# Optimization experiments

Hardware: AMD Instinct MI355X
Metric: run time of the kernel (lower is better)

The kernel has to match this reference:

```python
import jax
import jax.numpy as jnp
from jax import lax

D_MODEL = 2048
BATCH = 2
SEQ = 4096
DEPTH = 4
DEC_BATCH = 16
DEC_SEQ = 32
PAST_LEN = 1024

CHUNK = 64
N_MIXERS = 3
N_A = (DEPTH + 2) // 3
N_B = (DEPTH + 1) // 3
N_C = DEPTH // 3
D_FF = 4 * D_MODEL
H_A = 16
DH_A = D_MODEL // H_A
LEFT_CHUNKS = 8
REL_CLIP = 128
H_B = 16
KV_B = 4
DH_B = D_MODEL // H_B
H_IDX = 16
D_IDX = 64
TOPK_MAX = 256
Q_BLOCK = 128
B_SIZES = (H_B * DH_B, KV_B * DH_B, KV_B * DH_B, H_IDX * D_IDX, D_IDX, H_IDX)
B_IN_DIM = sum(B_SIZES)
HK_C = 16
HV_C = 32
DK_C = 128
DV_C = 128
CONV_W = 4
C_QK_DIM = HK_C * DK_C
C_V_DIM = HV_C * DV_C
C_CONV_DIM = 2 * C_QK_DIM + C_V_DIM
C_IN_DIM = C_CONV_DIM + C_V_DIM + 2 * HV_C
ALPHA = (2.0 * DEPTH) ** 0.25
BETA_INIT = (8.0 * DEPTH) ** -0.25
LN_EPS = 1e-5
RMS_EPS = 1e-6


def _split(y, sizes):
    out, off = [], 0
    for s in sizes:
        out.append(y[..., off:off + s])
        off += s
    return out


def _layer_norm(x, g, b):
    xf = x.astype(jnp.float32)
    mu = jnp.mean(xf, axis=-1, keepdims=True)
    var = jnp.mean(jnp.square(xf - mu), axis=-1, keepdims=True)
    return ((xf - mu) * lax.rsqrt(var + LN_EPS)).astype(x.dtype) * g + b


def _sq_relu_mlp(x, w1, w2):
    h = jax.nn.relu(x @ w1)
    return (h * h) @ w2


def _band_attention(q, k, v, q_pos, k_pos, rel_bias):
    s = jnp.einsum('bqhd,bkhd->bhqk', q, k, preferred_element_type=jnp.float32) * (DH_A ** -0.5)
    rel = jnp.clip(q_pos[:, None] - k_pos[None, :], -REL_CLIP, REL_CLIP) + REL_CLIP
    s = s + rel_bias[:, rel].astype(jnp.float32)[None]
    q_chunk = q_pos // CHUNK
    k_chunk = k_pos // CHUNK
    visible = ((k_pos[None, :] >= 0)
               & (k_chunk[None, :] <= q_chunk[:, None])
               & (k_chunk[None, :] >= q_chunk[:, None] - LEFT_CHUNKS))
    s = jnp.where(visible[None, None], s, -jnp.inf)
    p = jax.nn.softmax(s, axis=-1)
    return jnp.einsum('bhqk,bkhd->bqhd', p.astype(v.dtype), v)


def _a_project(x, w_in):
    B, T, _ = x.shape
    q, k, v = _split(x @ w_in, (D_MODEL, D_MODEL, D_MODEL))
    return (q.reshape(B, T, H_A, DH_A), k.reshape(B, T, H_A, DH_A), v.reshape(B, T, H_A, DH_A))


def _mixer_a_prompt(x, w_in, rel_bias, w_out):
    B, T, _ = x.shape
    q, k, v = _a_project(x, w_in)
    pad = LEFT_CHUNKS * CHUNK
    band = pad + CHUNK
    kp = jnp.pad(k, ((0, 0), (pad, 0), (0, 0), (0, 0)))
    vp = jnp.pad(v, ((0, 0), (pad, 0), (0, 0), (0, 0)))

    def one_chunk(c):
        start = c * CHUNK
        q_c = lax.dynamic_slice_in_dim(q, start, CHUNK, axis=1)
        k_c = lax.dynamic_slice_in_dim(kp, start, band, axis=1)
        v_c = lax.dynamic_slice_in_dim(vp, start, band, axis=1)
        q_pos = start + jnp.arange(CHUNK)
        k_pos = start - pad + jnp.arange(band)
        return _band_attention(q_c, k_c, v_c, q_pos, k_pos, rel_bias)

    o = lax.map(one_chunk, jnp.arange(T // CHUNK))
    o = jnp.moveaxis(o, 0, 1).reshape(B, T, D_MODEL)
    keep = min(pad, T)
    return o @ w_out, k[:, T - keep:], v[:, T - keep:]


def _mixer_a_sample(x, k_cache, v_cache, w_in, rel_bias, w_out):
    B, S, _ = x.shape
    past = k_cache.shape[1]
    q, k, v = _a_project(x, w_in)
    kk = jnp.concatenate([k_cache, k], axis=1)
    vv = jnp.concatenate([v_cache, v], axis=1)
    q_pos = PAST_LEN + jnp.arange(S)
    k_pos = PAST_LEN - past + jnp.arange(past + S)
    o = _band_attention(q, kk, vv, q_pos, k_pos, rel_bias)
    return o.reshape(B, S, D_MODEL) @ w_out, k, v


def _b_project(x, w_in):
    B, T, _ = x.shape
    q, k, v, qi, ki, wi = _split(x @ w_in, B_SIZES)
    return (q.reshape(B, T, H_B, DH_B), k.reshape(B, T, KV_B, DH_B), v.reshape(B, T, KV_B, DH_B),
            qi.reshape(B, T, H_IDX, D_IDX), ki, wi)


def _dsa_attend(q, qi, wi, q_pos, k_all, v_all, ki_all, n_sel):
    B, Tq = q.shape[0], q.shape[1]
    L = k_all.shape[1]
    k_pos = jnp.arange(L)
    logits = jnp.einsum('bqhd,bsd->bqhs', qi, ki_all, preferred_element_type=jnp.float32) * (D_IDX ** -0.5)
    score = jnp.einsum('bqh,bqhs->bqs', wi.astype(jnp.float32) * (H_IDX ** -0.5), jax.nn.relu(logits))
    admissible = (k_pos[None, :] // CHUNK) <= (q_pos[:, None] // CHUNK)
    score = jnp.where(admissible[None], score, -jnp.inf)
    top_val, top_idx = lax.top_k(score, n_sel)
    sel_ok = jnp.isfinite(top_val)
    gather = jax.vmap(lambda rows, idx: rows[idx])
    k_sel = gather(k_all, top_idx)
    v_sel = gather(v_all, top_idx)
    qg = q.reshape(B, Tq, KV_B, H_B // KV_B, DH_B)
    s = jnp.einsum('bqhgd,bqshd->bqhgs', qg, k_sel, preferred_element_type=jnp.float32) * (DH_B ** -0.5)
    s = jnp.where(sel_ok[:, :, None, None, :], s, -jnp.inf)
    p = jax.nn.softmax(s, axis=-1)
    o = jnp.einsum('bqhgs,bqshd->bqhgd', p.astype(v_sel.dtype), v_sel)
    return o.reshape(B, Tq, H_B * DH_B)


def _mixer_b_prompt(x, w_in, w_out):
    B, T, _ = x.shape
    q, k, v, qi, ki, wi = _b_project(x, w_in)
    n_sel = min(TOPK_MAX, T // 4)

    def one_block(c):
        start = c * Q_BLOCK
        sl = lambda a: lax.dynamic_slice_in_dim(a, start, Q_BLOCK, axis=1)
        return _dsa_attend(sl(q), sl(qi), sl(wi), start + jnp.arange(Q_BLOCK), k, v, ki, n_sel)

    o = lax.map(one_block, jnp.arange(T // Q_BLOCK))
    o = jnp.moveaxis(o, 0, 1).reshape(B, T, D_MODEL)
    return o @ w_out, k, v, ki


def _mixer_b_sample(x, k_cache, v_cache, ki_cache, w_in, w_out):
    B, S, _ = x.shape
    q, k, v, qi, ki, wi = _b_project(x, w_in)
    kk = jnp.concatenate([k_cache, k], axis=1)
    vv = jnp.concatenate([v_cache, v], axis=1)
    kki = jnp.concatenate([ki_cache, ki], axis=1)
    n_sel = min(TOPK_MAX, kk.shape[1] // 4)
    o = _dsa_attend(q, qi, wi, PAST_LEN + jnp.arange(S), kk, vv, kki, n_sel)
    return o @ w_out, k, v, ki


def _causal_conv_silu(u, buf, w):
    T = u.shape[1]
    ext = jnp.concatenate([buf, u], axis=1)
    out = ext[:, 0:T] * w[0]
    for j in range(1, CONV_W):
        out = out + ext[:, j:j + T] * w[j]
    return jax.nn.silu(out), ext[:, ext.shape[1] - (CONV_W - 1):]


def _l2norm(a):
    af = a.astype(jnp.float32)
    return af * lax.rsqrt(jnp.sum(af * af, axis=-1, keepdims=True) + RMS_EPS)


def _gated_delta_rule(q, k, v, g, beta, s0):
    B, T, H, DK = q.shape
    DV = v.shape[-1]
    C = min(CHUNK, T)
    n = T // C

    def chunks(a):
        return jnp.moveaxis(a.reshape((B, n, C) + a.shape[2:]), 1, 0)

    incl = jnp.tril(jnp.ones((C, C), dtype=bool))
    strict = jnp.tril(jnp.ones((C, C), dtype=bool), k=-1)

    def step(S, blk):
        qc, kc, vc, gc, bc = blk
        qh = qc.transpose(0, 2, 1, 3)
        kh = kc.transpose(0, 2, 1, 3)
        vh = vc.transpose(0, 2, 1, 3)
        G = jnp.cumsum(gc.transpose(0, 2, 1), axis=-1)
        bh = bc.transpose(0, 2, 1)[..., None]
        diff = G[..., :, None] - G[..., None, :]
        d_incl = jnp.exp(jnp.where(incl, diff, -jnp.inf))
        d_strict = jnp.where(strict, d_incl, 0.0)
        kb = kh * bh
        m = jnp.einsum('bhid,bhjd->bhij', kb, kh) * d_strict
        rhs = jnp.concatenate([vh * bh, kb * jnp.exp(G)[..., None]], axis=-1)
        sol = lax.linalg.triangular_solve(m + jnp.eye(C, dtype=m.dtype), rhs,
                                          left_side=True, lower=True, unit_diagonal=True)
        u = sol[..., :DV] - sol[..., DV:] @ S
        o = (qh * jnp.exp(G)[..., None]) @ S + (jnp.einsum('bhid,bhjd->bhij', qh, kh) * d_incl) @ u
        g_last = G[..., -1:]
        S = S * jnp.exp(g_last)[..., None] + jnp.einsum(
            'bhcd,bhce->bhde', kh * jnp.exp(g_last - G)[..., None], u)
        return S, o.transpose(0, 2, 1, 3)

    S, o = lax.scan(step, s0, (chunks(q), chunks(k), chunks(v), chunks(g), chunks(beta)))
    return jnp.moveaxis(o, 0, 1).reshape(B, T, H, DV), S


def _mixer_c(x, conv_buf, s0, w_in, conv_w, a_log, dt_bias, norm_w, w_out):
    B, T, _ = x.shape
    qkv, z, b_raw, a_raw = _split(x @ w_in, (C_CONV_DIM, C_V_DIM, HV_C, HV_C))
    qkv, new_buf = _causal_conv_silu(qkv, conv_buf, conv_w)
    q, k, v = _split(qkv, (C_QK_DIM, C_QK_DIM, C_V_DIM))
    rep = HV_C // HK_C
    q = jnp.repeat(_l2norm(q.reshape(B, T, HK_C, DK_C)) * (DK_C ** -0.5), rep, axis=2)
    k = jnp.repeat(_l2norm(k.reshape(B, T, HK_C, DK_C)), rep, axis=2)
    v = v.reshape(B, T, HV_C, DV_C).astype(jnp.float32)
    beta = jax.nn.sigmoid(b_raw.astype(jnp.float32))
    g = -jnp.exp(a_log.astype(jnp.float32)) * jax.nn.softplus(a_raw.astype(jnp.float32) + dt_bias.astype(jnp.float32))
    o, s_new = _gated_delta_rule(q, k, v, g, beta, s0.astype(jnp.float32))
    o = o * lax.rsqrt(jnp.mean(o * o, axis=-1, keepdims=True) + RMS_EPS) * norm_w.astype(jnp.float32)
    o = o * jax.nn.silu(z.reshape(B, T, HV_C, DV_C).astype(jnp.float32))
    return o.astype(x.dtype).reshape(B, T, C_V_DIM) @ w_out, new_buf, s_new


def setup_inputs(seed: int = 0) -> dict:
    key = jax.random.key(seed)
    ks = jax.random.split(key, 26)
    f32 = jnp.float32

    def nrm(i, shape, scale):
        return scale * jax.random.normal(ks[i], shape, f32)

    a_band = min(LEFT_CHUNKS * CHUNK, PAST_LEN)
    return {
        'x_prompt': nrm(0, (BATCH, SEQ, D_MODEL), 1.0),
        'x_sample': nrm(1, (DEC_BATCH, DEC_SEQ, D_MODEL), 1.0),
        'cache_a_k': nrm(2, (N_A, DEC_BATCH, a_band, H_A, DH_A), 1.0),
        'cache_a_v': nrm(3, (N_A, DEC_BATCH, a_band, H_A, DH_A), 1.0),
        'cache_b_k': nrm(4, (N_B, DEC_BATCH, PAST_LEN, KV_B, DH_B), 1.0),
        'cache_b_v': nrm(5, (N_B, DEC_BATCH, PAST_LEN, KV_B, DH_B), 1.0),
        'cache_b_kidx': nrm(6, (N_B, DEC_BATCH, PAST_LEN, D_IDX), 1.0),
        'state_c_conv': nrm(7, (N_C, DEC_BATCH, CONV_W - 1, C_CONV_DIM), 1.0),
        'state_c_ssm': nrm(8, (N_C, DEC_BATCH, HV_C, DK_C, DV_C), 0.1),
        'a_w_in': nrm(9, (N_A, D_MODEL, 3 * D_MODEL), D_MODEL ** -0.5),
# ... rest of the reference not shown
```

## Files before the change

kernel.hip:

```cpp
#include <hip/hip_runtime.h>
#include <cstdio>
#include <cstdint>
namespace pg8 {
#define PG8_LAS __attribute__((address_space(3)))
typedef unsigned short bf16_t;
typedef short bf16x8 __attribute__((ext_vector_type(8)));
typedef float f32x4 __attribute__((ext_vector_type(4)));
typedef unsigned u32x4 __attribute__((ext_vector_type(4)));
constexpr int BM = 256, BK = 64, HALF = 128, HTB = HALF * BK * 2  , STAGE_BYTES = 8 * HTB, NXCD = 8, WGM = 8;

__host__ __device__ __forceinline__ int lds_byte(int r, int c) { const int st = (r >> 4) * 2 + (c >> 5), rr = r & 15, cc = c & 31, ob = rr * 64 + cc * 2; return st * 1024 + (ob ^ (((ob >> 9) & 1) << 5)); }
__host__ __device__ __forceinline__ void stage_rc(int b, int& R, int& C) { const int st = b / 1024, sb = b % 1024, swz = sb ^ (((sb >> 9) & 1) << 5); R = (st >> 1) * 16 + swz / 64; C = (st & 1) * 32 + (swz % 64) / 2; }
__host__ __device__ __forceinline__ int perm32(int rho) { const int n = rho >> 4, i = rho & 15; return 8 * (i >> 2) + 4 * n + (i & 3); }

struct Unit { int pm, pn, k0, nt, ks; };
struct Gemm { const bf16_t* A; const bf16_t* Bt; int M, N, K; };

struct StaticOrder {
    int nM, nN, nwg, G, c, Kt;
    __host__ __device__ void init(int M, int N, int G_, int c_, int K_) { nM = M / BM; nN = N / BM; nwg = nM * nN; G = G_; c = c_; Kt = K_ / BK; }
    __host__ __device__ bool next(int i, Unit& u) const {
        const long L = (long)i * G + c; if (L >= nwg) return false;
        int wgid = (int)L; { const int q = nwg / NXCD, r = nwg % NXCD, xcd = wgid % NXCD, off = wgid / NXCD; wgid = (xcd < r ? xcd * (q + 1) : r * (q + 1) + (xcd - r) * q) + off; }
        const int nig = WGM * nN, gid = wgid / nig, fm = gid * WGM, gsz = (nM - fm) < WGM ? (nM - fm) : WGM;
// ... 423 lines not shown
  __syncthreads();
#undef SLOAD
#undef SWRITE
#undef SWAIT
#undef RESC
}

struct MaskAPrompt {
  const float* bias;
  int qc, kc0, qoff;
  __device__ __forceinline__ void apply(f32x16& p0, f32x16& p1, int j, int r32, int hi) const {
    const int dc = qc - (kc0 + j);
    if (dc < 0 || dc > 8) {
#pragma unroll
      for (int r = 0; r < 16; ++r) { p0[r] = -INFINITY; p1[r] = -INFINITY; }
    } else if (dc >= 3) { const float b = bias[256];
#pragma unroll
      for (int r = 0; r < 16; ++r) { p0[r] += b; p1[r] += b; }
    } else { int base = dc * 64 + qoff + r32 + 128; asm volatile("" : "+v"(base));
#pragma unroll
      for (int r = 0; r < 16; ++r) { const int i0 = base - crow(r, hi), i1 = i0 - 32;
        p0[r] += bias[min(max(i0, 0), 256)]; p1[r] += bias[min(max(i1, 0), 256)]; }
    }
  }
};
struct MaskASample {
  const float* bias;
  __device__ __forceinline__ void apply(f32x16& p0, f32x16& p1, int j, int r32, int hi) const {
    int base = 512 + r32 + 128 - 64 * j; asm volatile("" : "+v"(base));
#pragma unroll
    for (int r = 0; r < 16; ++r) { const int k0 = crow(r, hi), i0 = base - k0, i1 = i0 - 32;
      p0[r] = (64 * j + k0 < 544) ? p0[r] + bias[min(max(i0, 0), 256)] : -INFINITY;
      p1[r] = (64 * j + 32 + k0 < 544) ? p1[r] + bias[min(max(i1, 0), 256)] : -INFINITY; }
  }
};
struct MaskBits {
  const unsigned* mrow;
  __device__ __forceinline__ void apply(f32x16& p0, f32x16& p1, int j, int r32, int hi) const {
    const unsigned w0 = mrow[2 * j], w1 = mrow[2 * j + 1];
#pragma unroll
    for (int r = 0; r < 16; ++r) { const int k0 = crow(r, hi);
      p0[r] = ((w0 >> k0) & 1u) ? p0[r] : -INFINITY; p1[r] = ((w1 >> k0) & 1u) ? p1[r] : -INFINITY; }
  }
};
#undef KSWZ
#undef SBAR
}

struct Args { const float* in[N_IN]; float* out; unsigned char* ws; int ph_lo, ph_hi; };
typedef const __attribute__((address_space(4))) Args* KArgs;
__device__ __forceinline__ KArgs kargs() { KArgs k = (KArgs)__builtin_amdgcn_kernarg_segment_ptr(); asm volatile("" : "+s"(k)); return k; }
struct Frame {
    LAS unsigned char* lds;
    int tid, lane, wave, G, vcu;
};
__device__ __forceinline__ Frame relaunder(Frame F) { int l = __builtin_amdgcn_mbcnt_hi(~0u, __builtin_amdgcn_mbcnt_lo(~0u, 0u)); asm volatile("" : "+v"(l)); F.lane = l; F.tid = F.wave * 64 + l; return F; }
__device__ __forceinline__ int launder_s(int x) { asm volatile("" : "+s"(x)); return x; }
#ifndef EXP_WJ
#define EXP_WJ j
#endif
#ifndef EXP_S0MUL
#define EXP_S0MUL
#endif
#ifndef PROBE_SCALE
#define PROBE_SCALE 1.0f
#endif

__device__ __forceinline__ void transpose_item(const float* __restrict__ W, int K, int N, bf16* __restrict__ WT, LAS float* scr, int item, int nblk, int lane) {
    const int kb = item / nblk, nb = item - kb * nblk, k0 = 64 * kb, n0 = 32 * nb;
    const int kr = lane >> 3, nq = (lane & 7) * 4; const bool ok = n0 + nq < N;
    f32x4 v[8];
#pragma unroll
    for (int i = 0; i < 8; ++i) v[i] = ok ? *(const f32x4*)(W + (size_t)(k0 + 8 * i + kr) * N + n0 + nq) : (f32x4){0.f, 0.f, 0.f, 0.f};
#pragma unroll
    for (int i = 0; i < 8; ++i) { LAS float* d = scr + (8 * i + kr) * 33 + nq; d[0] = v[i][0]; d[1] = v[i][1]; d[2] = v[i][2]; d[3] = v[i][3]; }
    LDS_WAIT(); asm volatile("" ::: "memory");
    const int c = lane & 7;
#pragma unroll
    for (int j = 0; j < 4; ++j) { const int nn = (lane >> 3) + 8 * j; const LAS float* s = scr + (8 * c) * 33 + nn;
        v4u o; o.x = pk2(s[0 * 33], s[1 * 33]); o.y = pk2(s[2 * 33], s[3 * 33]); o.z = pk2(s[4 * 33], s[5 * 33]); o.w = pk2(s[6 * 33], s[7 * 33]);
        *(v4u*)(WT + (size_t)(n0 + nn) * K + k0 + 8 * c) = o; }
    LDS_WAIT(); asm volatile("" ::: "memory");
}
__device__ __forceinline__ void transpose_item2(const float* __restrict__ W, int K, int N, bf16* __restrict__ WT, LAS float* scr, int item, int nblk, int lane) {
    const int kb = item / nblk, nb = item - kb * nblk, k0 = 64 * kb, n0 = 32 * nb;
    const int kr = lane >> 3, nq = (lane & 7) * 4; const bool ok0 = n0 + nq < N, ok1 = n0 + 32 + nq < N;
    f32x4 v[2][8];
#pragma unroll
    for (int i = 0; i < 8; ++i) { const float* src = W + (size_t)(k0 + 8 * i + kr) * N + n0 + nq;
        v[0][i] = ok0 ? *(const f32x4*)src : (f32x4){0.f, 0.f, 0.f, 0.f}; v[1][i] = ok1 ? *(const f32x4*)(src + 32) : (f32x4){0.f, 0.f, 0.f, 0.f}; }
#pragma unroll
    for (int hh = 0; hh < 2; ++hh)
#pragma unroll
        for (int i = 0; i < 8; ++i) { LAS float* d = scr + hh * 2112 + (8 * i + kr) * 33 + nq; d[0] = v[hh][i][0]; d[1] = v[hh][i][1]; d[2] = v[hh][i][2]; d[3] = v[hh][i][3]; }
    LDS_WAIT(); asm volatile("" ::: "memory");
    const int c = lane & 7;
#pragma unroll
    for (int hh = 0; hh < 2; ++hh)
#pragma unroll
        for (int j = 0; j < 4; ++j) { const int nn = (lane >> 3) + 8 * j; const LAS float* sp = scr + hh * 2112 + (8 * c) * 33 + nn;
            v4u o; o.x = pk2(sp[0 * 33], sp[1 * 33]); o.y = pk2(sp[2 * 33], sp[3 * 33]); o.z = pk2(sp[4 * 33], sp[5 * 33]); o.w = pk2(sp[6 * 33], sp[7 * 33]);
            *(v4u*)(WT + (size_t)(n0 + 32 * hh + nn) * K + k0 + 8 * c) = o; }
    LDS_WAIT(); asm volatile("" ::: "memory");
}
__device__ __forceinline__ void cvt_rows(const Frame& F0, const float* __restrict__ src, bf16* __restrict__ dst, size_t n8) {
    const Frame F = relaunder(F0);
    for (size_t i = (size_t)blockIdx.x * NTHR + F.tid; i < n8; i += (size_t)F.G * NTHR) {
        const f32x4 a = *(const f32x4*)(src + i * 8), b = *(const f32x4*)(src + i * 8 + 4); store8_bf16(dst + i * 8, a, b); }
}
__device__ __forceinline__ void copy_f32(const Frame& F0, const float* __restrict__ src, float* __restrict__ dst, size_t n4) {
    const Frame F = relaunder(F0);
    for (size_t i = (size_t)blockIdx.x * NTHR + F.tid; i < n4; i += (size_t)F.G * NTHR) *(f32x4*)(dst + i * 4) = *(const f32x4*)(src + i * 4);
}
__device__ __forceinline__ void cat_rows(const Frame& F0, const float* __restrict__ src, bf16* __restrict__ dst, int nb, int rows, int w, int dst_rows, int zero_lo) {
    const Frame F = relaunder(F0);
    const int w8 = w / 8; const size_t per_b = (size_t)rows * w8, n = per_b * nb;
    for (size_t i = (size_t)blockIdx.x * NTHR + F.tid; i < n; i += (size_t)F.G * NTHR) {
        const size_t b = i / per_b, r = i - b * per_b;
        const f32x4 x = *(const f32x4*)(src + i * 8), y = *(const f32x4*)(src + i * 8 + 4); store8_bf16(dst + (b * dst_rows) * w + r * 8, x, y); }
    const size_t zper = (size_t)(dst_rows - zero_lo) * w8, zn = zper * nb;
    unsigned z0 = 0u; asm volatile("" : "+v"(z0)); const v4u zz = {z0, z0, z0, z0};
    for (size_t i = (size_t)blockIdx.x * NTHR + F.tid; i < zn; i += (size_t)F.G * NTHR) {
        const size_t b = i / zper, r = i - b * zper; *(v4u*)(dst + (b * dst_rows + zero_lo) * w + r * 8) = zz; }
}

template <bool DEFERRED> __device__ __forceinline__ void convert_weights(const Frame& F, KArgs a, const int gw, const int NGW) {
    LAS float* scr = (LAS float*)(F.lds + F.wave * 18432);
    unsigned char* ws = a->ws;
    constexpr int I_AIN = 32 * 192, I_AOUT = 32 * 64, I_BIN = 32 * (B_NP / 32), I_BOUT = 32 * 64, I_CIN = 32 * (C_NP / 32), I_COUT = 64 * 64, I_M1 = 32 * 256, I_M2 = 128 * 64;
    if constexpr (!DEFERRED) {
        constexpr int NITEMS = I_AIN + I_AOUT + I_BIN + I_BOUT + I_CIN + 2 * I_M1 + 2 * I_M2;
        for (int it = 2 * gw; it < NITEMS; it += 2 * NGW) {
            int r = it;
            if (r < I_AIN) { transpose_item2(a->in[I_AWIN], DM, A_N, (bf16*)(ws + WS_WA_IN), scr, r, 192, F.lane); continue; } r -= I_AIN;
            if (r < I_AOUT) { transpose_item2(a->in[I_AWOUT], DM, DM, (bf16*)(ws + WS_WA_OUT), scr, r, 64, F.lane); continue; } r -= I_AOUT;
            if (r < I_BIN) { transpose_item2(a->in[I_BWIN], DM, B_N, (bf16*)(ws + WS_WB_IN), scr, r, B_NP / 32, F.lane); continue; } r -= I_BIN;
            if (r < I_BOUT) { transpose_item2(a->in[I_BWOUT], DM, DM, (bf16*)(ws + WS_WB_OUT), scr, r, 64, F.lane); continue; } r -= I_BOUT;
            if (r < I_CIN) { transpose_item2(a->in[I_CWIN], DM, C_N, (bf16*)(ws + WS_WC_IN), scr, r, C_NP / 32, F.lane); continue; } r -= I_CIN;
            if (r < 2 * I_M1) { const int j = r / I_M1; r -= j * I_M1; transpose_item2(a->in[I_W1] + (size_t)j * DM * DFF, DM, DFF, (bf16*)(ws + WS_W1) + (size_t)j * DFF * DM, scr, r, 256, F.lane); continue; } r -= 2 * I_M1;
            { const int j = r / I_M2; r -= j * I_M2; transpose_item2(a->in[I_W2] + (size_t)j * DFF * DM, DFF, DM, (bf16*)(ws + WS_W2) + (size_t)j * DM * DFF, scr, r, 64, F.lane); }
        }
    } else {
        constexpr int NITEMS = I_COUT + I_AIN + I_AOUT + 2 * I_M1 + 2 * I_M2;
        for (int it = 2 * gw; it < NITEMS; it += 2 * NGW) {
            int r = it;
            if (r < I_COUT) { transpose_item2(a->in[I_CWOUT], C_VD, DM, (bf16*)(ws + WS_WC_OUT), scr, r, 64, F.lane); continue; } r -= I_COUT;
            if (r < I_AIN) { transpose_item2(a->in[I_AWIN] + (size_t)DM * A_N, DM, A_N, (bf16*)(ws + WS_WA_IN) + (size_t)A_N * DM, scr, r, 192, F.lane); continue; } r -= I_AIN;
            if (r < I_AOUT) { transpose_item2(a->in[I_AWOUT] + (size_t)DM * DM, DM, DM, (bf16*)(ws + WS_WA_OUT) + (size_t)DM * DM, scr, r, 64, F.lane); continue; } r -= I_AOUT;
            if (r < 2 * I_M1) { const int j = 2 + r / I_M1; r -= (j - 2) * I_M1; transpose_item2(a->in[I_W1] + (size_t)j * DM * DFF, DM, DFF, (bf16*)(ws + WS_W1) + (size_t)j * DFF * DM, scr, r, 256, F.lane); continue; } r -= 2 * I_M1;
            { const int j = 2 + r / I_M2; r -= (j - 2) * I_M2; transpose_item2(a->in[I_W2] + (size_t)j * DFF * DM, DFF, DM, (bf16*)(ws + WS_W2) + (size_t)j * DM * DFF, scr, r, 64, F.lane); }
        }
    }
}
__device__ __forceinline__ void p0_prologue(const Frame& F0, KArgs a) {
    const Frame F = relaunder(F0);
    unsigned char* ws = a->ws;
    convert_weights<false>(F, a, blockIdx.x * NWAVES + F.wave, F.G * NWAVES);
    cvt_rows(F, a->in[I_XP], (bf16*)(ws + WS_XN), (size_t)NP * DM / 8);
    cvt_rows(F, a->in[I_XS], (bf16*)(ws + WS_XN) + (size_t)NP * DM, (size_t)NS * DM / 8);
#ifdef TEST_IN8
    if (blockIdx.x == 0 && F.tid == 0) { const float* p = a->in[I_SCS]; ((float*)(ws + WS_SIDE))[0] = p[0] + p[TEST_IN8]; }
#endif
}

struct FnAqkv {
    bf16* qkv; float* out; bf16* catk; bf16* catv; int j;
    __device__ __forceinline__ void operator()(int row, int col, f32x4 v0, f32x4 v1, const pg8::Unit& u) const {
        store8_bf16(qkv + (size_t)row * A_N + col, v0, v1);
        if (u.pn >= 8) {
            const bool isV = u.pn >= 16; const int c = col - (isV ? 4096 : 2048);
            if (u.pm >= 32) {
                const int r = row - NP;
                store8_f32(out + (isV ? O_AVS : O_AKS) + ((size_t)j * 512 + r) * 2048 + c, v0, v1);
                store8_bf16((isV ? catv : catk) + ((size_t)(r >> 5) * A_CATROWS + 512 + (r & 31)) * 2048 + c, v0, v1);
            } else if ((u.pm & 15) >= 14) {
                const int b = u.pm >> 4, tp = (row & 4095) - 3584;
                store8_f32(out + (isV ? O_AVP : O_AKP) + (((size_t)j * 2 + b) * 512 + tp) * 2048 + c, v0, v1);
            }
        }
    }
};
struct FnMix {
    float* mix; float* part;
    __device__ __forceinline__ void operator()(int row, int col, f32x4 v0, f32x4 v1, const pg8::Unit& u) const {
        if (u.pm >= 32) store8_bf16((bf16*)part + ((size_t)u.ks * NS + (row - NP)) * DM + col, v0, v1);
        else store8_bf16((bf16*)mix + (size_t)row * DM + col, v0, v1);
    }
};
struct FnRelu2 {
    bf16* h;
    __device__ __forceinline__ void operator()(int row, int col, f32x4 v0, f32x4 v1, const pg8::Unit&) const {
#pragma unroll
        for (int i = 0; i < 4; ++i) { const float a = fmaxf(v0[i], 0.f), b = fmaxf(v1[i], 0.f); v0[i] = a * a; v1[i] = b * b; }
        store8_bf16(h + (size_t)row * DFF + col, v0, v1);
    }
};
struct FnBproj {
    bf16* big; float* out; float* wi; bf16* catk; bf16* catv; bf16* cati;
    __device__ __forceinline__ void operator()(int row, int col, f32x4 v0, f32x4 v1, const pg8::Unit& u) const {
        store8_bf16(big + (size_t)row * B_NP + col, v0, v1);
        const bool smp = u.pm >= 32; const int r = row - NP;
        if (u.pn >= 8 && u.pn < 12) {
            const bool isV = u.pn >= 10; const int c = col - (isV ? 2560 : 2048);
            if (smp) { store8_f32(out + (isV ? O_BVS : O_BKS) + (size_t)r * 512 + c, v0 * PROBE_SCALE, v1 * PROBE_SCALE);
                       store8_bf16((isV ? catv : catk) + ((size_t)(r >> 5) * B_CATROWS + 1024 + (r & 31)) * 512 + c, v0, v1); }
            else store8_f32(out + (isV ? O_BVP : O_BKP) + (size_t)row * 512 + c, v0 * PROBE_SCALE, v1 * PROBE_SCALE);
        } else if (u.pn == 16) {
            const int c = col - 4096;
            if (c < 64) {
                if (smp) { store8_f32(out + O_BIS + (size_t)r * 64 + c, v0 * PROBE_SCALE, v1 * PROBE_SCALE);
                           store8_bf16(cati + ((size_t)(r >> 5) * B_CATROWS + 1024 + (r & 31)) * 64 + c, v0, v1); }
                else store8_f32(out + O_BIP + (size_t)row * 64 + c, v0 * PROBE_SCALE, v1 * PROBE_SCALE);
            } else if (c < 80) store8_f32(wi + (size_t)row * 16 + (c - 64), v0, v1);
        }
    }
};

struct FnCproj {
    bf16* big; float* out; float* side;
    __device__ __forceinline__ void operator()(int row, int col, f32x4 v0, f32x4 v1, const pg8::Unit& u) const {
        if (col < 12288) {
            store8_bf16(big + (size_t)row * C_NP + col, v0, v1);
            if (col < 8192) {
                if (u.pm >= 32) { const int r = row - NP, s = r & 31; if (s >= 29) store8_f32(out + O_CCS + ((size_t)(r >> 5) * 3 + (s - 29)) * 8192 + col, v0, v1); }
                else { const int t = row & 4095; if (t >= 4093) store8_f32(out + O_CCP + ((size_t)(row >> 12) * 3 + (t - 4093)) * 8192 + col, v0, v1); }
            }
        } else if (col < 12352) store8_f32(side + (size_t)row * 64 + (col - 12288), v0, v1);
    }
};

__device__ __forceinline__ void ln_phase(const Frame& F0, const float* __restrict__ xin_p, const float* __restrict__ xin_s, const bool x_f32, const float* __restrict__ mix, const float* __restrict__ part,
                                         const float* __restrict__ g, const float* __restrict__ bb, float* __restrict__ yout  , bf16* __restrict__ xn) {
    const Frame F = relaunder(F0);
// ... 421 lines not shown
                { const int tz_ = tn < nvalid ? tn : 0; const bf16* zr_ = big + (size_t)(row0_ + tz_) * C_NP + 8192 + hv * 128 + sub * 16; P.z0 = *(const v4u*)zr_; P.z1 = *(const v4u*)(zr_ + 8); }          \
                P.decay = ((const float*)(ws + SC_DECAY))[uid_]; } while (0)
#define SCAN_STAGE(P) do { { const int t_ = tid >> 4, c8_ = (tid & 15) * 8; *(v4u*)(Wl + t_ * 136 + c8_) = P.w0; *(v4u*)(Wl + (t_ + 32) * 136 + c8_) = P.w1; *(v4u*)(Ql + t_ * 136 + c8_) = P.q0; *(v4u*)(Ql + (t_ + 32) * 136 + c8_) = P.q1; } \
                { const int dk_ = tid >> 3, c8_ = (tid & 7) * 8; *(v4u*)(Kl + dk_ * 72 + c8_) = P.k0; *(v4u*)(Kl + (dk_ + 64) * 72 + c8_) = P.k1; *(v4u*)(Al + dk_ * 72 + c8_) = P.aq; } } while (0)
            ScanPf cur, nxt;
            SCAN_FETCH(cur, 0);
            SCAN_STAGE(cur);
            nxt = cur;
            for (int step = 0; step < nsteps; ++step) {
                const int row0 = smp ? NP + seq * 32 : seq * SEQ + step * 64;
                if (!smp && !few && step + 1 == C_TLATE) {
                    if (tid == 0) { unsigned sp = 0u; while (__hip_atomic_load(lpw, __ATOMIC_RELAXED, __HIP_MEMORY_SCOPE_AGENT) < (unsigned)(G - 64) && ++sp < (1u << 20)) __builtin_amdgcn_s_sleep(2);
                        __builtin_amdgcn_fence(__ATOMIC_ACQUIRE, "agent"); asm volatile("s_waitcnt vmcnt(0)" ::: "memory"); }
                    __syncthreads();
                }
                if (step + 1 < nsteps) SCAN_FETCH(nxt, step + 1);
#pragma unroll
                for (int q = 0; q < 4; ++q) {
                    v2u w0, w1; w0.x = pk2(S0[4 * q], S0[4 * q + 1]); w0.y = pk2(S0[4 * q + 2], S0[4 * q + 3]); w1.x = pk2(S1[4 * q], S1[4 * q + 1]); w1.y = pk2(S1[4 * q + 2], S1[4 * q + 3]);
                    *(v2u*)(St + dvc * 136 + (2 * mt) * 32 + 8 * q + 4 * h) = w0; *(v2u*)(St + dvc * 136 + (2 * mt + 1) * 32 + 8 * q + 4 * h) = w1; }
                f32x16c u;
#define SCAN_U0(q, W) do { u[4 * q] = __uint_as_float(W.x << 16); u[4 * q + 1] = __uint_as_float(W.x & 0xffff0000u); u[4 * q + 2] = __uint_as_float(W.y << 16); u[4 * q + 3] = __uint_as_float(W.y & 0xffff0000u); } while (0)
                SCAN_U0(0, cur.u0); SCAN_U0(1, cur.u1); SCAN_U0(2, cur.u2); SCAN_U0(3, cur.u3);
                __syncthreads();
                f32x16c ws_acc = {}, o = {};
#pragma unroll
                for (int s = 0; s < 8; ++s) { const bf16x8 bS = *(const bf16x8*)(St + dvc * 136 + 16 * s + 8 * h);
                    ws_acc = __builtin_amdgcn_mfma_f32_32x32x16_bf16(*(const bf16x8*)(Wl + (mt * 32 + r32) * 136 + 16 * s + 8 * h), bS, ws_acc, 0, 0, 0);
                    o = __builtin_amdgcn_mfma_f32_32x32x16_bf16(*(const bf16x8*)(Ql + (mt * 32 + r32) * 136 + 16 * s + 8 * h), bS, o, 0, 0, 0); }
#pragma unroll
                for (int r = 0; r < 16; ++r) u[r] -= ws_acc[r];
#pragma unroll
                for (int q = 0; q < 4; ++q) { v2u w; w.x = pk2(u[4 * q], u[4 * q + 1]); w.y = pk2(u[4 * q + 2], u[4 * q + 3]); *(v2u*)(ut + dvc * 72 + mt * 32 + 8 * q + 4 * h) = w; }
                __syncthreads();
                const float decay = cur.decay;
#pragma unroll
                for (int r = 0; r < 16; ++r) { S0[r] *= decay; S1[r] *= decay; }
#pragma unroll
                for (int s = 0; s < 4; ++s) { const bf16x8 bU = *(const bf16x8*)(ut + dvc * 72 + 16 * s + 8 * h);
                    o = __builtin_amdgcn_mfma_f32_32x32x16_bf16(*(const bf16x8*)(Al + (mt * 32 + r32) * 72 + 16 * s + 8 * h), bU, o, 0, 0, 0);
                    S0 = __builtin_amdgcn_mfma_f32_32x32x16_bf16(*(const bf16x8*)(Kl + ((2 * mt) * 32 + r32) * 72 + 16 * s + 8 * h), bU, S0, 0, 0, 0);
                    S1 = __builtin_amdgcn_mfma_f32_32x32x16_bf16(*(const bf16x8*)(Kl + ((2 * mt + 1) * 32 + r32) * 72 + 16 * s + 8 * h), bU, S1, 0, 0, 0); }
#pragma unroll
                for (int r = 0; r < 16; ++r) ol[(mt * 32 + crow16(r, h)) * 132 + dvc] = o[r];
                __syncthreads();
                { float v[16]; float ss = 0.f;
#pragma unroll
                  for (int e = 0; e < 16; ++e) { v[e] = ol[tn * 132 + sub * 16 + e]; ss = fmaf(v[e], v[e], ss); }
                  ss += __shfl_xor(ss, 1); ss += __shfl_xor(ss, 2); ss += __shfl_xor(ss, 4);
                  const float rs = rsqrtf(ss * (1.f / 128.f) + RMS_EPS);
                  if (tn < nvalid) {
                      const unsigned zw[8] = {cur.z0.x, cur.z0.y, cur.z0.z, cur.z0.w, cur.z1.x, cur.z1.y, cur.z1.z, cur.z1.w};
                      float y[16];
#pragma unroll
                      for (int e = 0; e < 16; ++e) { const float z = (e & 1) ? __uint_as_float(zw[e >> 1] & 0xffff0000u) : __uint_as_float(zw[e >> 1] << 16); y[e] = v[e] * rs * normw[sub * 16 + e] * siluf_(z); }
                      v4u o0, o1; o0.x = pk2(y[0], y[1]); o0.y = pk2(y[2], y[3]); o0.z = pk2(y[4], y[5]); o0.w = pk2(y[6], y[7]); o1.x = pk2(y[8], y[9]); o1.y = pk2(y[10], y[11]); o1.z = pk2(y[12], y[13]); o1.w = pk2(y[14], y[15]);
                      bf16* dst = og + (size_t)(row0 + tn) * C_VD + hv * 128 + sub * 16; *(v4u*)dst = o0; *(v4u*)(dst + 8) = o1; } }
                __syncthreads();
                if (step + 1 < nsteps) { SCAN_STAGE(nxt); cur = nxt; }
            }
            { float* so = a->out + (smp ? O_CSS : O_CSP) + ((size_t)(seq * 32 + hv) * 128) * 128;
#pragma unroll
              for (int r = 0; r < 16; ++r) { so[(size_t)((2 * mt) * 32 + crow16(r, h)) * 128 + dvc] = S0[r]; so[(size_t)((2 * mt + 1) * 32 + crow16(r, h)) * 128 + dvc] = S1[r]; } }
#undef SCAN_FETCH
#undef SCAN_STAGE
#undef SCAN_U0
        }
    }
    { const Frame F = relaunder(F0); __syncthreads();
      if (few) convert_weights<true>(F, a, blockIdx.x * NWAVES + F.wave, G * NWAVES);
      else if (blockIdx.x >= 64) convert_weights<true>(F, a, ((int)blockIdx.x - 64) * NWAVES + F.wave, (G - 64) * NWAVES); }
}

template <int PH> __device__ __forceinline__ void run_phase(const Frame& F, const int layer) {
    const KArgs KA = kargs();
    unsigned char* ws = KA->ws;
    const int kind = layer % 3, j = layer / 3;
    if constexpr (PH == 0) { p0_prologue(F, KA); }
    if constexpr (PH == 1) {
        pg8::Gemm g{(const bf16*)(ws + WS_XN), (const bf16*)(ws + WS_WA_IN) + (size_t)j * A_N * DM, NTOK, A_N, DM};
        pg8::StaticOrder S; S.init(NTOK, A_N, F.G, launder_s((int)blockIdx.x), DM);
        pg8::EpiF<FnAqkv> E{{(bf16*)(ws + WS_BIG), KA->out, (bf16*)(ws + SA_CATK), (bf16*)(ws + SA_CATV), j}};
        pg8::gemm_phase<pg8::EpiF<FnAqkv>, pg8::StaticOrder, true, true>(F.lds, g, S, E, relaunder(F).tid);
        cat_rows(F, KA->in[I_CAK] + (size_t)j * 16 * 512 * 2048, (bf16*)(ws + SA_CATK), 16, 512, 2048, A_CATROWS, 544);
        cat_rows(F, KA->in[I_CAV] + (size_t)j * 16 * 512 * 2048, (bf16*)(ws + SA_CATV), 16, 512, 2048, A_CATROWS, 544);
    }
    if constexpr (PH == 2) attn_a_phase(F, ws, KA->in[I_ABIAS] + (size_t)j * 16 * 257);
    if constexpr (PH == 3) {
        pg8::Gemm g{(const bf16*)(ws + WS_XN), (const bf16*)(ws + WS_WB_IN), NTOK, B_NP, DM};
        pg8::StaticOrder S; S.init(NTOK, B_NP, F.G, launder_s((int)blockIdx.x), DM);
        pg8::EpiF<FnBproj> E{{(bf16*)(ws + WS_BIG), KA->out, (float*)(ws + WS_SIDE), (bf16*)(ws + SB_CATK), (bf16*)(ws + SB_CATV), (bf16*)(ws + SB_CATI)}};
        pg8::gemm_phase<pg8::EpiF<FnBproj>, pg8::StaticOrder, true, true>(F.lds, g, S, E, relaunder(F).tid);
        cat_rows(F, KA->in[I_CBK], (bf16*)(ws + SB_CATK), 16, 1024, 512, B_CATROWS, 1056);
        cat_rows(F, KA->in[I_CBV], (bf16*)(ws + SB_CATV), 16, 1024, 512, B_CATROWS, 1056);
        cat_rows(F, KA->in[I_CBI], (bf16*)(ws + SB_CATI), 16, 1024, 64, B_CATROWS, 1056);
    }
    if constexpr (PH == 4) idx_phase(F, ws);
    if constexpr (PH == 5) attn_b_phase(F, ws);
    if constexpr (PH == 6) {
        pg8::Gemm g{(const bf16*)(ws + WS_XN), (const bf16*)(ws + WS_WC_IN), NTOK, C_NP, DM};
        pg8::StaticOrder S; S.init(NTOK, C_NP, F.G, launder_s((int)blockIdx.x), DM);
        pg8::EpiF<FnCproj> E{{(bf16*)(ws + WS_BIG), KA->out, (float*)(ws + WS_SIDE)}};
        pg8::gemm_phase<pg8::EpiF<FnCproj>, pg8::StaticOrder, true, true>(F.lds, g, S, E, relaunder(F).tid);
    }
    if constexpr (PH == 7) { if (F.G > 64) c_prep_phase<0>(F, KA, (int)blockIdx.x, F.G, C_NEARLY); else c_prep_phase<2>(F, KA, (int)blockIdx.x, F.G, C_UNITS); }
    if constexpr (PH == 8) c_scan_phase(F, KA);
    if constexpr (PH == 9) {
        const bf16* wout = kind == 0 ? (const bf16*)(ws + WS_WA_OUT) + (size_t)j * DM * DM : kind == 1 ? (const bf16*)(ws + WS_WB_OUT) : (const bf16*)(ws + WS_WC_OUT);
        pg8::Gemm g{(const bf16*)(ws + WS_ATT), wout, NTOK, DM, kind == 2 ? C_VD : DM};
        pg8::SplitOrder S; S.init(launder_s((int)blockIdx.x), g.K);
        pg8::EpiF<FnMix> E{{(float*)(ws + WS_MIX), (float*)(ws + WS_PART)}};
        pg8::gemm_phase<pg8::EpiF<FnMix>, pg8::SplitOrder, true, true>(F.lds, g, S, E, relaunder(F).tid);
    }
    if constexpr (PH == 10) {
        ln_phase(F, KA->in[I_XP], KA->in[I_XS], layer == 0, (const float*)(ws + WS_MIX), (const float*)(ws + WS_PART), KA->in[I_LN1G] + layer * DM, KA->in[I_LN1B] + layer * DM, nullptr, (bf16*)(ws + WS_XN));
    }
    if constexpr (PH == 11) {
        pg8::Gemm g{(const bf16*)(ws + WS_XN), (const bf16*)(ws + WS_W1) + (size_t)layer * DFF * DM, NTOK, DFF, DM};
        pg8::StaticOrder S; S.init(NTOK, DFF, F.G, launder_s((int)blockIdx.x), DM);
        pg8::EpiF<FnRelu2> E{{(bf16*)(ws + WS_BIG)}};
        pg8::gemm_phase<pg8::EpiF<FnRelu2>, pg8::StaticOrder, true, true>(F.lds, g, S, E, relaunder(F).tid);
    }
    if constexpr (PH == 12) {
        pg8::Gemm g{(const bf16*)(ws + WS_BIG), (const bf16*)(ws + WS_W2) + (size_t)layer * DM * DFF, NTOK, DM, DFF};
        pg8::SplitOrder S; S.init(launder_s((int)blockIdx.x), DFF);
        pg8::EpiF<FnMix> E{{(float*)(ws + WS_MIX), (float*)(ws + WS_PART)}};
        pg8::gemm_phase<pg8::EpiF<FnMix>, pg8::SplitOrder, true, true>(F.lds, g, S, E, relaunder(F).tid);
    }
    if constexpr (PH == 13) ln_phase(F, KA->in[I_XP], KA->in[I_XS], false, (const float*)(ws + WS_MIX), (const float*)(ws + WS_PART), KA->in[I_LN2G] + layer * DM, KA->in[I_LN2B] + layer * DM, layer == DEPTH - 1 ? KA->out + O_YP : nullptr, (bf16*)(ws + WS_XN));
}

constexpr int LDS_BYTES = 147456, MISC_OFF = LDS_BYTES - 64;
#ifndef MK_SINGLE
#define MK_SINGLE 1
#endif
#ifndef MULTIK
__global__ void __launch_bounds__(NTHR, 2) mk_fwd(Args args) {
    extern __shared__ __attribute__((aligned(16))) unsigned char lds_raw[];
    Frame F; F.lds = (LAS unsigned char*)lds_raw;
    F.tid = threadIdx.x; F.lane = F.tid & 63; F.wave = __builtin_amdgcn_readfirstlane(F.tid >> 6);
    F.G = gridDim.x; { const int bx = blockIdx.x; F.vcu = (F.G % 8 == 0) ? (bx % 8) * (F.G / 8) + bx / 8 : bx; }
    const int lo = args.ph_lo, hi = args.ph_hi;
    volatile LAS unsigned* misc = (volatile LAS unsigned*)(F.lds + MISC_OFF);
    if (F.tid < 16) misc[F.tid] = 0u;
    __syncthreads();
    XcdBarrier bar; bar.bar = (unsigned*)(args.ws + WS_CTL) + CW_BAR; bar.x = 0; bar.st = misc;
    if (MK_SINGLE) bar = xcd_barrier_post((unsigned*)(args.ws + WS_CTL) + CW_BAR, misc);
#define IN(k) (lo <= (k) && (k) < hi)
#define SEAM(k) do { if (MK_SINGLE && hi > (k) + 1) xcd_barrier(bar); } while (0)
    if (IN(0)) { run_phase<0>(F, 0); SEAM(0); }
    for (int layer = 0; layer < DEPTH; ++layer) {
        const int kind = layer % 3, base = 1 + 8 * layer;
        if (kind == 0) {
            if (IN(base + 0)) { run_phase<1>(F, layer); SEAM(base + 0); }
            if (IN(base + 1)) { run_phase<2>(F, layer); SEAM(base + 1); }
        } else if (kind == 1) {
            if (IN(base + 0)) { run_phase<3>(F, layer); SEAM(base + 0); }
            if (IN(base + 1)) { run_phase<4>(F, layer); SEAM(base + 1); }
            if (IN(base + 2)) { run_phase<5>(F, layer); SEAM(base + 2); }
        } else {
            if (IN(base + 0)) { run_phase<6>(F, layer); SEAM(base + 0); }
            if (IN(base + 1)) { run_phase<7>(F, layer); SEAM(base + 1); }
            if (IN(base + 2)) { run_phase<8>(F, layer); SEAM(base + 2); }
        }
        if (IN(base + 3)) { run_phase<9>(F, layer); SEAM(base + 3); }
        if (IN(base + 4)) { run_phase<10>(F, layer); SEAM(base + 4); }
        if (IN(base + 5)) { run_phase<11>(F, layer); SEAM(base + 5); }
        if (IN(base + 6)) { run_phase<12>(F, layer); SEAM(base + 6); }
        if (IN(base + 7)) { run_phase<13>(F, layer); SEAM(base + 7); }
    }
#undef IN
#undef SEAM
}
#endif

#ifdef MULTIK
template <int PH> __global__ void __launch_bounds__(NTHR, 2) k_phase(Args args, int layer) {
    extern __shared__ __attribute__((aligned(16))) unsigned char lds_raw[];
// ... 53 lines not shown
```

Measured before the change: 5.480 ms.

## Assign cache concat work only to blocks idle in GEMM tail; revert paired transpose

The cache-row concatenation after the A and B projection GEMMs is now handed only to blocks that get no tail GEMM tile when the grid is 256 blocks. Blocks still busy with the last partial wave of tiles skip the copy, which is meant to balance load across the phase. Separately, weight conversion goes back from the two-tile transpose_item2 to the single-tile transpose_item with a smaller per-wave LDS scratch stride. That means more loop iterations but less register and LDS pressure per item.

```diff
diff --git a/kernel.hip b/kernel.hip
--- a/kernel.hip
+++ b/kernel.hip
@@ -529,27 +529,6 @@
         *(v4u*)(WT + (size_t)(n0 + nn) * K + k0 + 8 * c) = o; }
     LDS_WAIT(); asm volatile("" ::: "memory");
 }
-__device__ __forceinline__ void transpose_item2(const float* __restrict__ W, int K, int N, bf16* __restrict__ WT, LAS float* scr, int item, int nblk, int lane) {
-    const int kb = item / nblk, nb = item - kb * nblk, k0 = 64 * kb, n0 = 32 * nb;
-    const int kr = lane >> 3, nq = (lane & 7) * 4; const bool ok0 = n0 + nq < N, ok1 = n0 + 32 + nq < N;
-    f32x4 v[2][8];
-#pragma unroll
-    for (int i = 0; i < 8; ++i) { const float* src = W + (size_t)(k0 + 8 * i + kr) * N + n0 + nq;
-        v[0][i] = ok0 ? *(const f32x4*)src : (f32x4){0.f, 0.f, 0.f, 0.f}; v[1][i] = ok1 ? *(const f32x4*)(src + 32) : (f32x4){0.f, 0.f, 0.f, 0.f}; }
-#pragma unroll
-    for (int hh = 0; hh < 2; ++hh)
-#pragma unroll
-        for (int i = 0; i < 8; ++i) { LAS float* d = scr + hh * 2112 + (8 * i + kr) * 33 + nq; d[0] = v[hh][i][0]; d[1] = v[hh][i][1]; d[2] = v[hh][i][2]; d[3] = v[hh][i][3]; }
-    LDS_WAIT(); asm volatile("" ::: "memory");
-    const int c = lane & 7;
-#pragma unroll
-    for (int hh = 0; hh < 2; ++hh)
-#pragma unroll
-        for (int j = 0; j < 4; ++j) { const int nn = (lane >> 3) + 8 * j; const LAS float* sp = scr + hh * 2112 + (8 * c) * 33 + nn;
-            v4u o; o.x = pk2(sp[0 * 33], sp[1 * 33]); o.y = pk2(sp[2 * 33], sp[3 * 33]); o.z = pk2(sp[4 * 33], sp[5 * 33]); o.w = pk2(sp[6 * 33], sp[7 * 33]);
-            *(v4u*)(WT + (size_t)(n0 + 32 * hh + nn) * K + k0 + 8 * c) = o; }
-    LDS_WAIT(); asm volatile("" ::: "memory");
-}
 __device__ __forceinline__ void cvt_rows(const Frame& F0, const float* __restrict__ src, bf16* __restrict__ dst, size_t n8) {
     const Frame F = relaunder(F0);
     for (size_t i = (size_t)blockIdx.x * NTHR + F.tid; i < n8; i += (size_t)F.G * NTHR) {
@@ -559,43 +538,44 @@
     const Frame F = relaunder(F0);
     for (size_t i = (size_t)blockIdx.x * NTHR + F.tid; i < n4; i += (size_t)F.G * NTHR) *(f32x4*)(dst + i * 4) = *(const f32x4*)(src + i * 4);
 }
-__device__ __forceinline__ void cat_rows(const Frame& F0, const float* __restrict__ src, bf16* __restrict__ dst, int nb, int rows, int w, int dst_rows, int zero_lo) {
+__device__ __forceinline__ void cat_rows(const Frame& F0, const float* __restrict__ src, bf16* __restrict__ dst, int nb, int rows, int w, int dst_rows, int zero_lo, const int rank, const int nblk) {
+    if (rank < 0) return;
     const Frame F = relaunder(F0);
     const int w8 = w / 8; const size_t per_b = (size_t)rows * w8, n = per_b * nb;
-    for (size_t i = (size_t)blockIdx.x * NTHR + F.tid; i < n; i += (size_t)F.G * NTHR) {
+    for (size_t i = (size_t)rank * NTHR + F.tid; i < n; i += (size_t)nblk * NTHR) {
         const size_t b = i / per_b, r = i - b * per_b;
         const f32x4 x = *(const f32x4*)(src + i * 8), y = *(const f32x4*)(src + i * 8 + 4); store8_bf16(dst + (b * dst_rows) * w + r * 8, x, y); }
     const size_t zper = (size_t)(dst_rows - zero_lo) * w8, zn = zper * nb;
     unsigned z0 = 0u; asm volatile("" : "+v"(z0)); const v4u zz = {z0, z0, z0, z0};
-    for (size_t i = (size_t)blockIdx.x * NTHR + F.tid; i < zn; i += (size_t)F.G * NTHR) {
+    for (size_t i = (size_t)rank * NTHR + F.tid; i < zn; i += (size_t)nblk * NTHR) {
         const size_t b = i / zper, r = i - b * zper; *(v4u*)(dst + (b * dst_rows + zero_lo) * w + r * 8) = zz; }
 }
 
 template <bool DEFERRED> __device__ __forceinline__ void convert_weights(const Frame& F, KArgs a, const int gw, const int NGW) {
-    LAS float* scr = (LAS float*)(F.lds + F.wave * 18432);
+    LAS float* scr = (LAS float*)(F.lds + F.wave * 16384);
     unsigned char* ws = a->ws;
     constexpr int I_AIN = 32 * 192, I_AOUT = 32 * 64, I_BIN = 32 * (B_NP / 32), I_BOUT = 32 * 64, I_CIN = 32 * (C_NP / 32), I_COUT = 64 * 64, I_M1 = 32 * 256, I_M2 = 128 * 64;
     if constexpr (!DEFERRED) {
         constexpr int NITEMS = I_AIN + I_AOUT + I_BIN + I_BOUT + I_CIN + 2 * I_M1 + 2 * I_M2;
-        for (int it = 2 * gw; it < NITEMS; it += 2 * NGW) {
+        for (int it = gw; it < NITEMS; it += NGW) {
             int r = it;
-            if (r < I_AIN) { transpose_item2(a->in[I_AWIN], DM, A_N, (bf16*)(ws + WS_WA_IN), scr, r, 192, F.lane); continue; } r -= I_AIN;
-            if (r < I_AOUT) { transpose_item2(a->in[I_AWOUT], DM, DM, (bf16*)(ws + WS_WA_OUT), scr, r, 64, F.lane); continue; } r -= I_AOUT;
-            if (r < I_BIN) { transpose_item2(a->in[I_BWIN], DM, B_N, (bf16*)(ws + WS_WB_IN), scr, r, B_NP / 32, F.lane); continue; } r -= I_BIN;
-            if (r < I_BOUT) { transpose_item2(a->in[I_BWOUT], DM, DM, (bf16*)(ws + WS_WB_OUT), scr, r, 64, F.lane); continue; } r -= I_BOUT;
-            if (r < I_CIN) { transpose_item2(a->in[I_CWIN], DM, C_N, (bf16*)(ws + WS_WC_IN), scr, r, C_NP / 32, F.lane); continue; } r -= I_CIN;
-            if (r < 2 * I_M1) { const int j = r / I_M1; r -= j * I_M1; transpose_item2(a->in[I_W1] + (size_t)j * DM * DFF, DM, DFF, (bf16*)(ws + WS_W1) + (size_t)j * DFF * DM, scr, r, 256, F.lane); continue; } r -= 2 * I_M1;
-            { const int j = r / I_M2; r -= j * I_M2; transpose_item2(a->in[I_W2] + (size_t)j * DFF * DM, DFF, DM, (bf16*)(ws + WS_W2) + (size_t)j * DM * DFF, scr, r, 64, F.lane); }
+            if (r < I_AIN) { transpose_item(a->in[I_AWIN], DM, A_N, (bf16*)(ws + WS_WA_IN), scr, r, 192, F.lane); continue; } r -= I_AIN;
+            if (r < I_AOUT) { transpose_item(a->in[I_AWOUT], DM, DM, (bf16*)(ws + WS_WA_OUT), scr, r, 64, F.lane); continue; } r -= I_AOUT;
+            if (r < I_BIN) { transpose_item(a->in[I_BWIN], DM, B_N, (bf16*)(ws + WS_WB_IN), scr, r, B_NP / 32, F.lane); continue; } r -= I_BIN;
+            if (r < I_BOUT) { transpose_item(a->in[I_BWOUT], DM, DM, (bf16*)(ws + WS_WB_OUT), scr, r, 64, F.lane); continue; } r -= I_BOUT;
+            if (r < I_CIN) { transpose_item(a->in[I_CWIN], DM, C_N, (bf16*)(ws + WS_WC_IN), scr, r, C_NP / 32, F.lane); continue; } r -= I_CIN;
+            if (r < 2 * I_M1) { const int j = r / I_M1; r -= j * I_M1; transpose_item(a->in[I_W1] + (size_t)j * DM * DFF, DM, DFF, (bf16*)(ws + WS_W1) + (size_t)j * DFF * DM, scr, r, 256, F.lane); continue; } r -= 2 * I_M1;
+            { const int j = r / I_M2; r -= j * I_M2; transpose_item(a->in[I_W2] + (size_t)j * DFF * DM, DFF, DM, (bf16*)(ws + WS_W2) + (size_t)j * DM * DFF, scr, r, 64, F.lane); }
         }
     } else {
         constexpr int NITEMS = I_COUT + I_AIN + I_AOUT + 2 * I_M1 + 2 * I_M2;
-        for (int it = 2 * gw; it < NITEMS; it += 2 * NGW) {
+        for (int it = gw; it < NITEMS; it += NGW) {
             int r = it;
-            if (r < I_COUT) { transpose_item2(a->in[I_CWOUT], C_VD, DM, (bf16*)(ws + WS_WC_OUT), scr, r, 64, F.lane); continue; } r -= I_COUT;
-            if (r < I_AIN) { transpose_item2(a->in[I_AWIN] + (size_t)DM * A_N, DM, A_N, (bf16*)(ws + WS_WA_IN) + (size_t)A_N * DM, scr, r, 192, F.lane); continue; } r -= I_AIN;
-            if (r < I_AOUT) { transpose_item2(a->in[I_AWOUT] + (size_t)DM * DM, DM, DM, (bf16*)(ws + WS_WA_OUT) + (size_t)DM * DM, scr, r, 64, F.lane); continue; } r -= I_AOUT;
-            if (r < 2 * I_M1) { const int j = 2 + r / I_M1; r -= (j - 2) * I_M1; transpose_item2(a->in[I_W1] + (size_t)j * DM * DFF, DM, DFF, (bf16*)(ws + WS_W1) + (size_t)j * DFF * DM, scr, r, 256, F.lane); continue; } r -= 2 * I_M1;
-            { const int j = 2 + r / I_M2; r -= (j - 2) * I_M2; transpose_item2(a->in[I_W2] + (size_t)j * DFF * DM, DFF, DM, (bf16*)(ws + WS_W2) + (size_t)j * DM * DFF, scr, r, 64, F.lane); }
+            if (r < I_COUT) { transpose_item(a->in[I_CWOUT], C_VD, DM, (bf16*)(ws + WS_WC_OUT), scr, r, 64, F.lane); continue; } r -= I_COUT;
+            if (r < I_AIN) { transpose_item(a->in[I_AWIN] + (size_t)DM * A_N, DM, A_N, (bf16*)(ws + WS_WA_IN) + (size_t)A_N * DM, scr, r, 192, F.lane); continue; } r -= I_AIN;
+            if (r < I_AOUT) { transpose_item(a->in[I_AWOUT] + (size_t)DM * DM, DM, DM, (bf16*)(ws + WS_WA_OUT) + (size_t)DM * DM, scr, r, 64, F.lane); continue; } r -= I_AOUT;
+            if (r < 2 * I_M1) { const int j = 2 + r / I_M1; r -= (j - 2) * I_M1; transpose_item(a->in[I_W1] + (size_t)j * DM * DFF, DM, DFF, (bf16*)(ws + WS_W1) + (size_t)j * DFF * DM, scr, r, 256, F.lane); continue; } r -= 2 * I_M1;
+            { const int j = 2 + r / I_M2; r -= (j - 2) * I_M2; transpose_item(a->in[I_W2] + (size_t)j * DFF * DM, DFF, DM, (bf16*)(ws + WS_W2) + (size_t)j * DM * DFF, scr, r, 64, F.lane); }
         }
     }
 }
@@ -1183,8 +1163,9 @@
         pg8::StaticOrder S; S.init(NTOK, A_N, F.G, launder_s((int)blockIdx.x), DM);
         pg8::EpiF<FnAqkv> E{{(bf16*)(ws + WS_BIG), KA->out, (bf16*)(ws + SA_CATK), (bf16*)(ws + SA_CATV), j}};
         pg8::gemm_phase<pg8::EpiF<FnAqkv>, pg8::StaticOrder, true, true>(F.lds, g, S, E, relaunder(F).tid);
-        cat_rows(F, KA->in[I_CAK] + (size_t)j * 16 * 512 * 2048, (bf16*)(ws + SA_CATK), 16, 512, 2048, A_CATROWS, 544);
-        cat_rows(F, KA->in[I_CAV] + (size_t)j * 16 * 512 * 2048, (bf16*)(ws + SA_CATV), 16, 512, 2048, A_CATROWS, 544);
+        { const int ntail = (NTOK / 256) * (A_N / 256) % F.G, rk = F.G == 256 ? (int)blockIdx.x - ntail : (int)blockIdx.x, nbk = F.G == 256 ? F.G - ntail : F.G;
+          cat_rows(F, KA->in[I_CAK] + (size_t)j * 16 * 512 * 2048, (bf16*)(ws + SA_CATK), 16, 512, 2048, A_CATROWS, 544, rk, nbk);
+          cat_rows(F, KA->in[I_CAV] + (size_t)j * 16 * 512 * 2048, (bf16*)(ws + SA_CATV), 16, 512, 2048, A_CATROWS, 544, rk, nbk); }
     }
     if constexpr (PH == 2) attn_a_phase(F, ws, KA->in[I_ABIAS] + (size_t)j * 16 * 257);
     if constexpr (PH == 3) {
@@ -1192,9 +1173,10 @@
         pg8::StaticOrder S; S.init(NTOK, B_NP, F.G, launder_s((int)blockIdx.x), DM);
         pg8::EpiF<FnBproj> E{{(bf16*)(ws + WS_BIG), KA->out, (float*)(ws + WS_SIDE), (bf16*)(ws + SB_CATK), (bf16*)(ws + SB_CATV), (bf16*)(ws + SB_CATI)}};
         pg8::gemm_phase<pg8::EpiF<FnBproj>, pg8::StaticOrder, true, true>(F.lds, g, S, E, relaunder(F).tid);
-        cat_rows(F, KA->in[I_CBK], (bf16*)(ws + SB_CATK), 16, 1024, 512, B_CATROWS, 1056);
-        cat_rows(F, KA->in[I_CBV], (bf16*)(ws + SB_CATV), 16, 1024, 512, B_CATROWS, 1056);
-        cat_rows(F, KA->in[I_CBI], (bf16*)(ws + SB_CATI), 16, 1024, 64, B_CATROWS, 1056);
+        { const int ntail = (NTOK / 256) * (B_NP / 256) % F.G, rk = F.G == 256 ? (int)blockIdx.x - ntail : (int)blockIdx.x, nbk = F.G == 256 ? F.G - ntail : F.G;
+          cat_rows(F, KA->in[I_CBK], (bf16*)(ws + SB_CATK), 16, 1024, 512, B_CATROWS, 1056, rk, nbk);
+          cat_rows(F, KA->in[I_CBV], (bf16*)(ws + SB_CATV), 16, 1024, 512, B_CATROWS, 1056, rk, nbk);
+          cat_rows(F, KA->in[I_CBI], (bf16*)(ws + SB_CATI), 16, 1024, 64, B_CATROWS, 1056, rk, nbk); }
     }
     if constexpr (PH == 4) idx_phase(F, ws);
     if constexpr (PH == 5) attn_b_phase(F, ws);
```

Result: no change. 5.444 ms (-0.7%).
